# Kernel tuning notes

Measured on AMD Instinct MI355X. Metric: run time of the kernel, lower is better.

Reference implementation:

```python
import math, functools
import jax, jax.numpy as jnp
from jax import lax
import numpy as np

D_MODEL = 1024
BATCH = 16
SEQ = 256
DEPTH = 2
DEC_BATCH = 2
DEC_SEQ = 1024
PAST_LEN = 512

GRID_W = 64
MIX_W = D_MODEL
S5_W = D_MODEL // 4
S5_H = 16
S5_G = S5_W // S5_H
S5_P = 64
HG_W = D_MODEL // 4
HG_DK = 64
HG_DV = 64
HG_H = HG_W // HG_DK
HG_CHUNK = 16
NA_W = D_MODEL // 2
NA_D = 64
NA_H = NA_W // NA_D
NA_KH = 8
NA_KW = 16
Q_BLOCK = 128
D_FF = 4 * D_MODEL
IN_W = S5_W + 5 * HG_W + 3 * NA_W
EPS = 1e-6
NEG_INF = -1e30


def rms_norm(x, g):
    x32 = x.astype(jnp.float32)
    y = x32 * lax.rsqrt(jnp.mean(jnp.square(x32), axis=-1, keepdims=True) + EPS)
    return (y * g.astype(jnp.float32)).astype(x.dtype)


def _split_in(z):
    sizes = (S5_W, HG_W, HG_W, HG_W, HG_W, HG_W, NA_W, NA_W, NA_W)
    idx = np.cumsum(sizes)[:-1].tolist()
    return jnp.split(z, idx, axis=-1)


def _lin_rec_op(e1, e2):
    a1, b1 = e1
    a2, b2 = e2
    return a2 * a1, a2 * b1 + b2


def s5_mixer(u, l, P, s_init):
    B, L, _ = u.shape
    f32 = jnp.float32
    u32 = u.astype(f32)
    ug = u32.reshape(B, L, S5_G, S5_H).astype(jnp.complex64)
    y = P['s5_d'][l].astype(f32) * u32
    finals = []
    for d in range(2):
        a = lax.complex(P['s5_a_re'][l, d].astype(f32), P['s5_a_im'][l, d].astype(f32))
        dt = jnp.exp(P['s5_log_dt'][l, d].astype(f32))[:, None]
        a_bar = jnp.exp(a * dt)
        b_mat = lax.complex(P['s5_b_re'][l, d].astype(f32), P['s5_b_im'][l, d].astype(f32))
        b_bar = ((a_bar - 1.0) / a)[..., None] * b_mat
        c_mat = lax.complex(P['s5_c_re'][l, d].astype(f32), P['s5_c_im'][l, d].astype(f32))
        bu = jnp.einsum('blgh,gph->blgp', ug, b_bar)
        s0 = lax.complex(s_init[:, d, ..., 0].astype(f32), s_init[:, d, ..., 1].astype(f32))
        edge = L - 1 if d == 1 else 0
        bu = bu.at[:, edge].add(a_bar * s0)
        _, s = lax.associative_scan(_lin_rec_op, (jnp.broadcast_to(a_bar, bu.shape), bu),
                                    axis=1, reverse=(d == 1))
        y = y + jnp.real(jnp.einsum('blgp,ghp->blgh', s, c_mat)).reshape(B, L, S5_W)
        fin = s[:, edge]
        finals.append(jnp.stack([jnp.real(fin), jnp.imag(fin)], axis=-1))
    xg = jax.nn.gelu(y)
    out = xg * jax.nn.sigmoid(xg @ P['s5_w_glu'][l].astype(f32) + P['s5_b_glu'][l].astype(f32))
    return out.astype(u.dtype), jnp.stack(finals, axis=1)


def gla_chunked(q, k, v, logf, s0):
    B, L, H, dk = q.shape
    dv = v.shape[-1]
    nc = L // HG_CHUNK
    q, k, logf = (t.reshape(B, nc, HG_CHUNK, H, dk) for t in (q, k, logf))
    v = v.reshape(B, nc, HG_CHUNK, H, dv)
    b = jnp.cumsum(logf, axis=2)
    b_last = b[:, :, -1]
    causal = jnp.tril(jnp.ones((HG_CHUNK, HG_CHUNK), dtype=bool))[:, :, None, None]
    decay = jnp.exp(jnp.where(causal, b[:, :, :, None] - b[:, :, None], -jnp.inf))
    att = jnp.einsum('bntshd,bnthd,bnshd->bnhts', decay, q, k)
    o_intra = jnp.einsum('bnhts,bnshe->bnthe', att, v)
    k_to_end = k * jnp.exp(b_last[:, :, None] - b)
    kv = jnp.einsum('bnshd,bnshe->bnhde', k_to_end, v)

    def step(S, inp):
        dec, kv_c = inp
        return dec[..., None] * S + kv_c, S

    s_fin, s_start = lax.scan(step, s0, (jnp.swapaxes(jnp.exp(b_last), 0, 1), jnp.swapaxes(kv, 0, 1)))
    s_start = jnp.swapaxes(s_start, 0, 1)
    o_inter = jnp.einsum('bnthd,bnhde->bnthe', q * jnp.exp(b), s_start)
    return (o_intra + o_inter).reshape(B, L, H, dv), s_fin


def hgrn2_mixer(hq, hff, hfb, hi, hgate, l, P, s_init):
    B, L, _ = hq.shape
    f32 = jnp.float32
    lb_all = jnp.cumsum(jax.nn.softmax(P['hg_lb'].astype(f32), axis=0), axis=0)
    lb = (lb_all - lb_all[0])[l]
    shp = (B, L, HG_H, HG_DK)
    q = jax.nn.silu(hq.astype(f32)).reshape(shp)
    v = hi.astype(f32).reshape(B, L, HG_H, HG_DV)
    o = jnp.zeros((B, L, HG_H, HG_DV), f32)
    finals = []
    for d, zf in enumerate((hff, hfb)):
        f = (lb + (1.0 - lb) * jax.nn.sigmoid(zf.astype(f32))).reshape(shp)
        logf = jnp.log(f)
        k = 1.0 - f
        qd, kd, vd, lfd = q, k, v, logf
        if d == 1:
            qd, kd, vd, lfd = (jnp.flip(t, axis=1) for t in (qd, kd, vd, lfd))
        od, sd = gla_chunked(qd, kd, vd, lfd, s_init[:, d].astype(f32))
        if d == 1:
            od = jnp.flip(od, axis=1)
        o = o + od
        finals.append(sd)
    o = rms_norm(o, P['hg_norm'][l]).reshape(B, L, HG_W) * jax.nn.silu(hgate.astype(f32))
    return o.astype(hq.dtype), jnp.stack(finals, axis=1)


def ctx_attention(q, k, v):
    B, Lc, H, dh = q.shape
    nb = Lc // Q_BLOCK
    scale = dh ** -0.5
    qb = jnp.transpose(q.reshape(B, nb, Q_BLOCK, H, dh), (1, 0, 2, 3, 4))

    def blk(qi):
        s = jnp.einsum('bqhd,bkhd->bhqk', qi, k).astype(jnp.float32) * scale
        p = jax.nn.softmax(s, axis=-1).astype(v.dtype)
        return jnp.einsum('bhqk,bkhd->bqhd', p, v)

    o = lax.map(blk, qb)
    return jnp.transpose(o, (1, 0, 2, 3, 4)).reshape(B, Lc, H * dh)


def na_latent(q, k, v, k_ctx, v_ctx, rpb):
    B, L, H, dh = q.shape
    rows = L // GRID_W
    kh = min(NA_KH, rows)
    scale = dh ** -0.5
    qg = q.reshape(B, rows, GRID_W, H, dh)
    kg = k.reshape(B, rows, GRID_W, H, dh)
    vg = v.reshape(B, rows, GRID_W, H, dh)
    col = jnp.arange(GRID_W)
    c_start = jnp.clip(col - NA_KW // 2, 0, GRID_W - NA_KW)
    in_win = (col[None, :] >= c_start[:, None]) & (col[None, :] < c_start[:, None] + NA_KW)
    dc_idx = jnp.clip(col[None, :] - col[:, None] + NA_KW - 1, 0, 2 * NA_KW - 2)
    col_bias = rpb.astype(jnp.float32)[:, :, dc_idx]

    def one_row(r):
        r_start = jnp.clip(r - kh // 2, 0, rows - kh)
        q_r = lax.dynamic_index_in_dim(qg, r, axis=1, keepdims=False)
        k_r = lax.dynamic_slice_in_dim(kg, r_start, kh, axis=1)
        v_r = lax.dynamic_slice_in_dim(vg, r_start, kh, axis=1)
        dr_idx = r_start + jnp.arange(kh) - r + NA_KH - 1
        bias = jnp.transpose(col_bias[:, dr_idx], (0, 2, 1, 3))
        s_win = jnp.einsum('bqhd,bakhd->bhqak', q_r, k_r).astype(jnp.float32) * scale + bias
        s_win = jnp.where(in_win[:, None, :], s_win, NEG_INF)
        s_ctx = jnp.einsum('bqhd,bchd->bhqc', q_r, k_ctx).astype(jnp.float32) * scale
        s = jnp.concatenate([s_win.reshape(B, H, GRID_W, kh * GRID_W), s_ctx], axis=-1)
        p = jax.nn.softmax(s, axis=-1).astype(v.dtype)
        p_win = p[..., :kh * GRID_W].reshape(B, H, GRID_W, kh, GRID_W)
        p_ctx = p[..., kh * GRID_W:]
        return (jnp.einsum('bhqak,bakhd->bqhd', p_win, v_r)
                + jnp.einsum('bhqc,bchd->bqhd', p_ctx, v_ctx))

    o = lax.map(one_row, jnp.arange(rows))
    return jnp.transpose(o, (1, 0, 2, 3, 4)).reshape(B, L, H * dh)


def _ada(cvec, l, P):
    return jax.nn.silu(cvec) @ P['w_ada'][l] + P['b_ada'][l]


def _layer(x, m, l, P, s5_init, hg_init, na_fn):
    B, L, _ = x.shape
    sh1, sc1, g1, sh2, sc2, g2 = jnp.split(m, 6, axis=-1)
    h = rms_norm(x, P['norm_mix'][l]) * (1.0 + sc1) + sh1
    u, hq, hff, hfb, hi, hgate, nq, nk, nv = _split_in(h @ P['w_in'][l])
    y_s5, s5_fin = s5_mixer(u, l, P, s5_init)
    y_hg, hg_fin = hgrn2_mixer(hq, hff, hfb, hi, hgate, l, P, hg_init)
    k = nk.reshape(B, L, NA_H, NA_D)
    v = nv.reshape(B, L, NA_H, NA_D)
    y_na = na_fn(nq.reshape(B, L, NA_H, NA_D), k, v)
    mix = jnp.concatenate([y_s5, y_hg, y_na.astype(x.dtype)], axis=-1) @ P['w_out'][l]
    x = x + g1 * mix
    h2 = rms_norm(x, P['norm_mlp'][l]) * (1.0 + sc2) + sh2
    x = x + g2 * (jnp.square(jax.nn.relu(h2 @ P['w_mlp1'][l])) @ P['w_mlp2'][l])
    return x, k, v, s5_fin, hg_fin


def setup_inputs(seed: int = 0) -> dict:
    key = jax.random.key(seed)
    ks = iter(jax.random.split(key, 40))
    f32 = jnp.float32

    def nrm(shape, scale=1.0):
        return scale * jax.random.normal(next(ks), shape, f32)

    return {
        'x_prompt': nrm((BATCH, SEQ, D_MODEL)),
        'x_sample': nrm((DEC_BATCH, DEC_SEQ, D_MODEL)),
        'cache_k': nrm((DEC_BATCH, DEPTH, PAST_LEN, NA_H, NA_D)),
        'cache_v': nrm((DEC_BATCH, DEPTH, PAST_LEN, NA_H, NA_D)),
        'state_s5': nrm((DEC_BATCH, DEPTH, 2, S5_G, S5_P, 2), 0.5),
        'state_hgrn': nrm((DEC_BATCH, DEPTH, 2, HG_H, HG_DK, HG_DV), 0.5),
        'c': nrm((DEC_BATCH, D_MODEL)),
        'c_ctx': nrm((D_MODEL,)),
        'w_ada': nrm((DEPTH, D_MODEL, 6 * D_MODEL), 0.5 * D_MODEL ** -0.5),
        'b_ada': nrm((DEPTH, 6 * D_MODEL), 0.01),
        'norm_mix': 1.0 + nrm((DEPTH, D_MODEL), 0.01),
        'norm_mlp': 1.0 + nrm((DEPTH, D_MODEL), 0.01),
        'w_in': nrm((DEPTH, D_MODEL, IN_W), D_MODEL ** -0.5),
        'w_out': nrm((DEPTH, MIX_W, D_MODEL), MIX_W ** -0.5),
        's5_a_re': -0.5 + nrm((DEPTH, 2, S5_G, S5_P), 0.01),
        's5_a_im': jnp.pi * jnp.arange(S5_P, dtype=f32) + nrm((DEPTH, 2, S5_G, S5_P), 0.01),
        's5_b_re': nrm((DEPTH, 2, S5_G, S5_P, S5_H), (2 * S5_H) ** -0.5),
        's5_b_im': nrm((DEPTH, 2, S5_G, S5_P, S5_H), (2 * S5_H) ** -0.5),
        's5_c_re': nrm((DEPTH, 2, S5_G, S5_H, S5_P), S5_P ** -0.5),
        's5_c_im': nrm((DEPTH, 2, S5_G, S5_H, S5_P), S5_P ** -0.5),
        's5_log_dt': jax.random.uniform(next(ks), (DEPTH, 2, S5_G), f32,
                                        minval=math.log(1e-3), maxval=math.log(1e-1)),
        's5_d': nrm((DEPTH, S5_W)),
        's5_w_glu': nrm((DEPTH, S5_W, S5_W), S5_W ** -0.5),
        's5_b_glu': nrm((DEPTH, S5_W), 0.01),
        'hg_lb': nrm((DEPTH, HG_W)),
        'hg_norm': 1.0 + nrm((DEPTH, HG_DV), 0.01),
        'na_rpb': nrm((DEPTH, NA_H, 2 * NA_KH - 1, 2 * NA_KW - 1), 0.1),
        'w_mlp1': nrm((DEPTH, D_MODEL, D_FF), D_MODEL ** -0.5),
        'w_mlp2': nrm((DEPTH, D_FF, D_MODEL), D_FF ** -0.5),
        'norm_final': 1.0 + nrm((D_MODEL,), 0.01),
    }


def reference(x_prompt, x_sample, cache_k, cache_v, state_s5, state_hgrn, c, c_ctx,
              w_ada, b_ada, norm_mix, norm_mlp, w_in, w_out,
              s5_a_re, s5_a_im, s5_b_re, s5_b_im, s5_c_re, s5_c_im, s5_log_dt, s5_d, s5_w_glu, s5_b_glu,
              hg_lb, hg_norm, na_rpb, w_mlp1, w_mlp2, norm_final):
    P = dict(w_ada=w_ada, b_ada=b_ada, norm_mix=norm_mix, norm_mlp=norm_mlp, w_in=w_in, w_out=w_out,
             s5_a_re=s5_a_re, s5_a_im=s5_a_im, s5_b_re=s5_b_re, s5_b_im=s5_b_im,
             s5_c_re=s5_c_re, s5_c_im=s5_c_im, s5_log_dt=s5_log_dt, s5_d=s5_d,
             s5_w_glu=s5_w_glu, s5_b_glu=s5_b_glu, hg_lb=hg_lb, hg_norm=hg_norm,
             w_mlp1=w_mlp1, w_mlp2=w_mlp2)
# ... rest of the reference not shown
```

## Files before the change

kernel.hip:

```cpp
#include <hip/hip_runtime.h>
#include <hip/hip_cooperative_groups.h>
#include <cstdio>
#include <cstdint>
namespace cg = cooperative_groups;

#ifndef ONE_LAUNCH
#define ONE_LAUNCH 1
#endif

typedef unsigned short bf16_t;
typedef short bf16x8 __attribute__((ext_vector_type(8)));
typedef float f32x4 __attribute__((ext_vector_type(4)));
typedef unsigned u32x4 __attribute__((ext_vector_type(4)));
typedef unsigned u32x2 __attribute__((ext_vector_type(2)));
typedef float f32x2 __attribute__((ext_vector_type(2)));

#define NTOK 6144
#define NCTX 4096
#define NPHASE 23

struct Params {
  const float *x_prompt, *x_sample, *cache_k, *cache_v, *state_s5, *state_hgrn, *c, *c_ctx;
  const float *w_ada, *b_ada, *norm_mix, *norm_mlp, *w_in, *w_out;
  const float *s5_a_re, *s5_a_im, *s5_b_re, *s5_b_im, *s5_c_re, *s5_c_im, *s5_log_dt, *s5_d, *s5_w_glu, *s5_b_glu;
  const float *hg_lb, *hg_norm, *na_rpb, *w_mlp1, *w_mlp2, *norm_final;
  float* out;
  bf16_t *wt_in, *wt_out, *wt_m1, *wt_m2, *wt_glu;
  float *adap, *mod, *uedge;
  bf16_t* z;
  bf16_t *h, *mix, *hid, *xg, *ckb, *cvb;
  float2 *apow, *bbar;
  float* ktab;
  bf16_t *atab, *wtab, *bts5;
  float* E;
  float *kv, *gdec, *sst, *obuf, *pbuf;
  unsigned* bar;
  int use_cg, pad_;
};

typedef const __attribute__((address_space(4))) Params& PRef;
typedef const __attribute__((address_space(4))) Params* PPtr;

#define OUT_CK 6291456
#define OUT_CV 10485760
#define OUT_S5 14680064
#define OUT_HG 14811136

__device__ __forceinline__ int otid() { int t = (int)__builtin_amdgcn_workitem_id_x(); asm volatile("" : "+v"(t)); return t; }
typedef __bf16 bf16x2_native __attribute__((ext_vector_type(2)));
typedef float f32x2_cv __attribute__((ext_vector_type(2)));
__device__ __forceinline__ unsigned pack2(float a, float b) {
  const f32x2_cv v = {a, b};
  return __builtin_bit_cast(unsigned, __builtin_convertvector(v, bf16x2_native));
}
__device__ __forceinline__ bf16_t f2bf(float f) { return __builtin_bit_cast(bf16_t, (__bf16)f); }
__device__ __forceinline__ float bf2f(bf16_t b) { return __uint_as_float(((unsigned)b) << 16); }
__device__ __forceinline__ float sigmoid_(float x) { return 1.f / (1.f + __expf(-x)); }
__device__ __forceinline__ float silu_(float x) { return x * sigmoid_(x); }
__device__ __forceinline__ float gelu_tanh(float y) {
  float t = 0.7978845608028654f * (y + 0.044715f * y * y * y);
  float th = 1.f - 2.f / (__expf(2.f * t) + 1.f);
  return 0.5f * y * (1.f + th);
}
__device__ __forceinline__ float wave_sum(float v) {
#pragma unroll
  for (int o = 32; o > 0; o >>= 1) v += __shfl_xor(v, o);
  return v;
}
__device__ __forceinline__ int variant_of(int n) { return n < NCTX ? 0 : 1 + ((n - NCTX) >> 10); }
__device__ __forceinline__ float lbv(PRef P, int l, int c) {
  if (l == 0) return 0.f;
  float x0 = P.hg_lb[c], x1 = P.hg_lb[256 + c];
  return 1.f / (1.f + __expf(x0 - x1));
}

__device__ __forceinline__ size_t blk_off(int r, int k, int K) {
  return ((size_t)(r >> 7) * (size_t)(K >> 5) + (size_t)(k >> 5)) * 4096 + (size_t)((r & 127) * 32 + (k & 31));
}
template <int NI = 4, bool HOT = false, bool PERM = false, class Epi>
__device__ __forceinline__ void gemm_tile(const bf16_t* __restrict__ A, const bf16_t* __restrict__ B, int nk,
                                          char* lds, Epi epi) {
  const int tid = otid(), lane = tid & 63, w = tid >> 6, wr = w >> 1, wc = w & 1, fr = lane & 15, fq = lane >> 4;
  constexpr int NB = NI / 2;
  f32x4 acc[4][NI];
#pragma unroll
  for (int i = 0; i < 4; ++i)
#pragma unroll
    for (int j = 0; j < NI; ++j) acc[i][j] = (f32x4){0.f, 0.f, 0.f, 0.f};
  u32x4 ra[2], rb[NB];
  const int wsw = (0x1320 >> ((((tid >> 2) >> 2) & 3) * 4)) & 3;
  const int loff0 = (tid >> 2) * 64 + (((tid & 3) ^ wsw) << 4);
  const int rsw = (0x1320 >> (((fr >> 2) & 3) * 4)) & 3;
  const int aoff = (wr * 64 + fr) * 64 + ((fq ^ rsw) << 4);
  const int boff = 8192 + (wc * (16 * NI) + fr) * 64 + ((fq ^ rsw) << 4);
  const bf16_t* Ap = A + tid * 8;
  const bf16_t* Bp = B + tid * 8;
#define GT_LOAD()                                                                          \
  {                                                                                        \
    _Pragma("unroll") for (int i = 0; i < 2; ++i) ra[i] = *(const u32x4*)(Ap + 2048 * i);  \
    _Pragma("unroll") for (int i = 0; i < NB; ++i) rb[i] = *(const u32x4*)(Bp + 2048 * i); \
  }
#define GT_STORE(buf_)                                                                                         \
  {                                                                                                            \
    _Pragma("unroll") for (int i = 0; i < 2; ++i) *(u32x4*)(lds + (buf_) * 16384 + loff0 + 4096 * i) = ra[i];  \
    _Pragma("unroll") for (int i = 0; i < NB; ++i) *(u32x4*)(lds + (buf_) * 16384 + 8192 + loff0 + 4096 * i) = rb[i]; \
  }
  __syncthreads();
  GT_LOAD();
  GT_STORE(0);
  if (nk > 1) { if (!HOT) { Ap += 4096; Bp += 4096; } GT_LOAD(); }
  __syncthreads();
  for (int kt = 0; kt < nk; ++kt) {
    const int cur = kt & 1;
    if (kt + 1 < nk) GT_STORE(cur ^ 1);
    if (kt + 2 < nk) { if (!HOT) { Ap += 4096; Bp += 4096; } GT_LOAD(); }
    __builtin_amdgcn_sched_barrier(0);
    {
      const char* sb = lds + cur * 16384;
      bf16x8 af[4], bfr[NI];
#pragma unroll
      for (int mi = 0; mi < 4; ++mi) af[mi] = *(const bf16x8*)(sb + aoff + 1024 * mi);
#pragma unroll
      for (int ni = 0; ni < NI; ++ni) bfr[ni] = *(const bf16x8*)(sb + boff + 1024 * ni);
#pragma unroll
      for (int mi = 0; mi < 4; ++mi)
#pragma unroll
        for (int ni = 0; ni < NI; ++ni)
          acc[mi][ni] = __builtin_amdgcn_mfma_f32_16x16x32_bf16(bfr[ni], af[mi], acc[mi][ni], 0, 0, 0);
    }
    __syncthreads();
  }
  if constexpr (PERM) {
#pragma unroll
    for (int mi = 0; mi < 4; ++mi)
#pragma unroll
      for (int k = 0; k < NI / 2; ++k) epi(wr * 64 + mi * 16 + fr, wc * (16 * NI) + k * 32 + fq * 8, acc[mi][2 * k], acc[mi][2 * k + 1]);
  } else {
#pragma unroll
    for (int mi = 0; mi < 4; ++mi)
#pragma unroll
      for (int ni = 0; ni < NI; ++ni) epi(wr * 64 + mi * 16 + fr, wc * (16 * NI) + ni * 16 + fq * 4, acc[mi][ni]);
  }
}

__device__ void transpose_tile(const float* __restrict__ src, bf16_t* __restrict__ dst, int K, int N, int t, char* lds) {
  float* T = (float*)lds;
  const int tid = otid();
  const int ntn = N >> 6, kt = t / ntn, nt = t % ntn;
  __syncthreads();
#pragma unroll
  for (int i = 0; i < 4; ++i) {
    const int idx = tid + 256 * i, kr = idx >> 4, n4 = idx & 15;
    const float4 v = *(const float4*)(src + (size_t)(kt * 64 + kr) * N + nt * 64 + n4 * 4);
    T[kr * 65 + n4 * 4 + 0] = v.x; T[kr * 65 + n4 * 4 + 1] = v.y; T[kr * 65 + n4 * 4 + 2] = v.z; T[kr * 65 + n4 * 4 + 3] = v.w;
  }
  __syncthreads();
#pragma unroll
  for (int i = 0; i < 2; ++i) {
    const int idx = tid + 256 * i, n = idx >> 3, kc = idx & 7;
    uint4 o;
    o.x = pack2(T[(kc * 8 + 0) * 65 + n], T[(kc * 8 + 1) * 65 + n]);
    o.y = pack2(T[(kc * 8 + 2) * 65 + n], T[(kc * 8 + 3) * 65 + n]);
    o.z = pack2(T[(kc * 8 + 4) * 65 + n], T[(kc * 8 + 5) * 65 + n]);
    o.w = pack2(T[(kc * 8 + 6) * 65 + n], T[(kc * 8 + 7) * 65 + n]);
    const int cfull = nt * 64 + n, c32 = cfull & 31, rho = ((c32 >> 2) & 1) * 16 + (c32 >> 3) * 4 + (c32 & 3);
    *(uint4*)(dst + blk_off((cfull & ~31) + rho, kt * 64 + kc * 8, K)) = o;
  }
}

__device__ void ada_unit(PRef P, int u, char* lds) {
  float* sv = (float*)lds;
  const int tid = otid();
  const int l = u / 384, r = u % 384, jb = r / 16, ks = r % 16;
  __syncthreads();
  if (tid < 192) {
    const int v = tid >> 6, k = ks * 64 + (tid & 63);
    const float cv = (v == 0) ? P.c_ctx[k] : P.c[(v - 1) * 1024 + k];
    sv[tid] = silu_(cv);
  }
  __syncthreads();
  const int j = jb * 256 + tid;
  const float* wp = P.w_ada + ((size_t)l * 1024 + ks * 64) * 6144 + j;
  float a0 = 0.f, a1 = 0.f, a2 = 0.f;
#pragma unroll 8
  for (int k = 0; k < 64; ++k) {
    const float wv = wp[(size_t)k * 6144];
    a0 += sv[k] * wv; a1 += sv[64 + k] * wv; a2 += sv[128 + k] * wv;
  }
  if (ks == 0) { const float bj = P.b_ada[l * 6144 + j]; a0 += bj; a1 += bj; a2 += bj; }
  float* mp = P.mod + (size_t)(l * 3) * 6144 + j;
  __hip_atomic_fetch_add(mp, a0, __ATOMIC_RELAXED, __HIP_MEMORY_SCOPE_AGENT);
  __hip_atomic_fetch_add(mp + 6144, a1, __ATOMIC_RELAXED, __HIP_MEMORY_SCOPE_AGENT);
  __hip_atomic_fetch_add(mp + 2 * 6144, a2, __ATOMIC_RELAXED, __HIP_MEMORY_SCOPE_AGENT);
}

__device__ void s5pre_unit(PRef P, int u, char* lds) {
  float2* apw = (float2*)lds;
  float2* bb = apw + 64 * 33;
  float2* cc = bb + 64 * 16;
  const int tid = otid();
  const int ldg = u >> 2, part = u & 3;
  __syncthreads();
  {
    const int p = tid & 63, q = tid >> 6;
    const float are = P.s5_a_re[ldg * 64 + p], aim = P.s5_a_im[ldg * 64 + p];
    const float dt = expf(P.s5_log_dt[ldg]);
    for (int k = q; k < 10; k += 4) {
      const int tau = (k < 8) ? part * 8 + k : (k == 8 ? 1 : 32);
// ... 238 lines not shown
  }
}

__device__ void win_phase(PRef P, int l, char* lds) {
  for (int u = blockIdx.x; u < 48 * 24; u += gridDim.x) {
    const int mt = u / 24, nt = u % 24, m0 = mt * 128, n0 = nt * 128;
    gemm_tile<4, false, true>(P.h + blk_off(m0, 0, 1024), P.wt_in + (size_t)l * 3072 * 1024 + blk_off(n0, 0, 1024), 32, lds,
      [&](int rl, int cl, f32x4 v, f32x4 w2) {
        const int n = m0 + rl, c = n0 + cl;
        u32x4 zo; zo.x = pack2(v[0], v[1]); zo.y = pack2(v[2], v[3]); zo.z = pack2(w2[0], w2[1]); zo.w = pack2(w2[2], w2[3]);
        *(u32x4*)(P.z + (size_t)n * 3072 + c) = zo;
        if (c < 256) {
          if (n < NCTX && ((n & 255) == 0 || (n & 255) == 255)) {
            float* ue = P.uedge + (size_t)((n >> 8) * 2 + ((n & 255) ? 1 : 0)) * 256 + c;
            *(f32x4*)ue = v; *(f32x4*)(ue + 4) = w2;
          }
          const int g = c >> 4;
          *(u32x4*)(P.bts5 + (size_t)g * 256 * 768 + blk_off(n >> 5, (n & 31) * 16 + (c & 15), 768)) = zo;
        }
        if (c >= 2048 && n < NCTX) {
          const int b = n >> 8, t = n & 255;
          float* dst = P.out + (c < 2560 ? OUT_CK : OUT_CV) + ((size_t)((b * 2 + l) * 256 + t)) * 512 + ((c - 2048) & 511);
          *(f32x4*)dst = v; *(f32x4*)(dst + 4) = w2;
        }
      });
  }
}

template <bool DUMMY = false>
__device__ void wout_phase(PRef P, int l, char* lds) {
  for (int u = blockIdx.x; u < 48 * 16; u += gridDim.x) {
    const int mt = u / 16, nt = u % 16, m0 = mt * 128, n0 = nt * 64;
    gemm_tile<2, false, true>(P.mix + blk_off(m0, 0, 1024), P.wt_out + (size_t)l * 1024 * 1024 + blk_off(n0, 0, 1024), 32, lds,
      [&](int rl, int cl, f32x4 v, f32x4 w2) {
        const int n = m0 + rl, c = n0 + cl;
        const float* gp = P.mod + ((size_t)(l * 3 + variant_of(n))) * 6144 + 2048 + c;
        f32x4* xp = (f32x4*)((DUMMY ? P.kv : P.out) + (size_t)n * 1024 + c);
        const f32x4* xs = (l == 0) ? (const f32x4*)((n < NCTX ? P.x_prompt + (size_t)n * 1024 : P.x_sample + (size_t)(n - NCTX) * 1024) + c) : xp;
        const f32x4 x0 = xs[0], x1 = xs[1];
        xp[0] = x0 + *(const f32x4*)gp * v; xp[1] = x1 + *(const f32x4*)(gp + 4) * w2;
      });
  }
}

__device__ void mlp1_phase(PRef P, int l, char* lds) {
  for (int u = blockIdx.x; u < 48 * 32; u += gridDim.x) {
    const int mt = u / 32, nt = u % 32, m0 = mt * 128, n0 = nt * 128;
    gemm_tile<4, false, true>(P.h + blk_off(m0, 0, 1024), P.wt_m1 + (size_t)l * 4096 * 1024 + blk_off(n0, 0, 1024), 32, lds,
      [&](int rl, int cl, f32x4 v, f32x4 w2) {
        const int n = m0 + rl, c = n0 + cl;
        const f32x4 z4 = (f32x4){0.f, 0.f, 0.f, 0.f};
        const f32x4 a = __builtin_elementwise_max(v, z4), b = __builtin_elementwise_max(w2, z4);
        const f32x4 aa = a * a, bb = b * b;
        u32x4 o; o.x = pack2(aa[0], aa[1]); o.y = pack2(aa[2], aa[3]); o.z = pack2(bb[0], bb[1]); o.w = pack2(bb[2], bb[3]);
        *(u32x4*)(P.hid + blk_off(n, c, 4096)) = o;
      });
  }
}

template <bool HOT>
__device__ void mlp1_dummy_phase(PRef P, int l, char* lds) {
  for (int u = blockIdx.x; u < 48 * 32; u += gridDim.x) {
    const int mt = u / 32, nt = u % 32, m0 = mt * 128, n0 = nt * 128;
    gemm_tile<4, HOT>(P.h + blk_off(m0, 0, 1024), P.wt_m1 + (size_t)l * 4096 * 1024 + blk_off(n0, 0, 1024), 32, lds,
      [&](int rl, int cl, f32x4 v) {
        if (v[0] == 12345.678f) P.kv[rl * 128 + cl] = v[1];
      });
  }
}

template <bool DUMMY = false>
__device__ void mlp2_phase(PRef P, int l, char* lds) {
  for (int u = blockIdx.x; u < 48 * 8 * 2; u += gridDim.x) {
    const int ks = u & 1, t = u >> 1, mt = t / 8, nt = t % 8, m0 = mt * 128, n0 = nt * 128;
    gemm_tile<4, false, true>(P.hid + blk_off(m0, ks * 2048, 4096), P.wt_m2 + (size_t)l * 1024 * 4096 + blk_off(n0, ks * 2048, 4096), 64, lds,
      [&](int rl, int cl, f32x4 v, f32x4 w2) {
        const int n = m0 + rl, c = n0 + cl;
        const float* gp = P.mod + ((size_t)(l * 3 + variant_of(n))) * 6144 + 5120 + c;
        const f32x4 g0 = *(const f32x4*)gp, g1 = *(const f32x4*)(gp + 4);
        if (ks == 0) {
          f32x4* xp = (f32x4*)((DUMMY ? P.kv : P.out) + (size_t)n * 1024 + c);
          const f32x4 x0 = xp[0], x1 = xp[1];
          xp[0] = x0 + g0 * v; xp[1] = x1 + g1 * w2;
        } else {
          f32x4* pp = (f32x4*)((DUMMY ? P.kv : P.pbuf) + (size_t)n * 1024 + c);
          pp[0] = g0 * v; pp[1] = g1 * w2;
        }
      });
  }
}

__device__ void s5e_unit(PRef P, int l, int u, char* lds) {
  const int g = u >> 2, mt = (u >> 1) & 1, nt = u & 1;
  gemm_tile(P.bts5 + (size_t)g * 256 * 768 + blk_off(nt * 128, 0, 768), P.wtab + (size_t)(l * 16 + g) * 256 * 512 + blk_off(mt * 128, 0, 512), 16, lds,
    [&](int rl, int cl, f32x4 v) {
      const int col = nt * 128 + rl, m = mt * 128 + cl;
      if (col < 192) *(f32x4*)(P.E + ((size_t)(g * 192 + col)) * 256 + m) = v;
    });
}

__device__ void s5y_unit(PRef P, int l, int u, char* lds) {
  const int g = u >> 4, mt = (u >> 1) & 7, nt = u & 1;
  gemm_tile<2>(P.bts5 + (size_t)g * 256 * 768 + blk_off(nt * 128, 0, 768), P.atab + (size_t)(l * 16 + g) * 512 * 768 + blk_off(mt * 64, 0, 768), 24, lds,
    [&](int rl, int cl, f32x4 v) {
      const int col = nt * 128 + rl, m = mt * 64 + cl;
      if (col < 192) {
        const int i = m >> 4, hh = m & 15, n = col * 32 + i;
        uint2 o; o.x = pack2(gelu_tanh(v[0]), gelu_tanh(v[1])); o.y = pack2(gelu_tanh(v[2]), gelu_tanh(v[3]));
        *(uint2*)(P.xg + blk_off(n, g * 16 + hh, 256)) = o;
      }
    });
}

__device__ void glu_unit(PRef P, int l, int u, char* lds) {
  {
    const int mt = u >> 1, nt = u & 1, m0 = mt * 128, n0 = nt * 128;
    gemm_tile<4, false, true>(P.xg + blk_off(m0, 0, 256), P.wt_glu + (size_t)l * 256 * 256 + blk_off(n0, 0, 256), 8, lds,
      [&](int rl, int cl, f32x4 v, f32x4 w2) {
        const int n = m0 + rl, c = n0 + cl;
        const u32x4 xv = *(const u32x4*)(P.xg + blk_off(n, c, 256));
        const float* bp = P.s5_b_glu + l * 256 + c;
        const f32x4 b0 = *(const f32x4*)bp, b1 = *(const f32x4*)(bp + 4);
        u32x4 o;
        o.x = pack2(bf2f((bf16_t)(xv.x & 0xffff)) * sigmoid_(v[0] + b0[0]), bf2f((bf16_t)(xv.x >> 16)) * sigmoid_(v[1] + b0[1]));
        o.y = pack2(bf2f((bf16_t)(xv.y & 0xffff)) * sigmoid_(v[2] + b0[2]), bf2f((bf16_t)(xv.y >> 16)) * sigmoid_(v[3] + b0[3]));
        o.z = pack2(bf2f((bf16_t)(xv.z & 0xffff)) * sigmoid_(w2[0] + b1[0]), bf2f((bf16_t)(xv.z >> 16)) * sigmoid_(w2[1] + b1[1]));
        o.w = pack2(bf2f((bf16_t)(xv.w & 0xffff)) * sigmoid_(w2[2] + b1[2]), bf2f((bf16_t)(xv.w >> 16)) * sigmoid_(w2[3] + b1[3]));
        *(u32x4*)(P.mix + blk_off(n, c, 1024)) = o;
      });
  }
}

__device__ void attn_unit(PRef P, int l, int unit, char* lds) {
  char* Ks = lds;
  bf16_t* Vt = (bf16_t*)(lds + 8192);
  float* rpbS = (float*)(lds + 8192 + 64 * 68 * 2);
  const int tid = otid(), lane = tid & 63, w = tid >> 6, fr = lane & 15, fq = lane >> 4;
  const bool lat = unit < 256;
  int b, h, qrow0, ntiles, r = 0, r_start = 0;
  if (lat) { b = unit >> 7; h = (unit >> 4) & 7; r = unit & 15; qrow0 = NCTX + b * 1024 + r * 64; ntiles = 16; r_start = min(max(r - 4, 0), 8); }
  else { const int v = unit - 256; b = v >> 5; h = (v >> 2) & 7; qrow0 = b * 256 + (v & 3) * 64; ntiles = 4; }
  __syncthreads();
  if (lat) for (int i = tid; i < 465; i += 256) rpbS[i] = P.na_rpb[(size_t)((l * 8 + h) * 15) * 31 + i];
  bf16x8 qf[2];
  {
    const bf16_t* zq = P.z + (size_t)(qrow0 + w * 16 + fr) * 3072 + 1536 + h * 64;
#pragma unroll
    for (int ks = 0; ks < 2; ++ks) {
      const bf16x8 a = *(const bf16x8*)(zq + ks * 32 + fq * 8);
#pragma unroll
      for (int j = 0; j < 8; ++j) qf[ks][j] = (short)f2bf(bf2f((bf16_t)a[j]) * 0.125f);
    }
  }
  const int bandw = __builtin_amdgcn_readfirstlane(min(max(w * 16 - 8, 0), 32));
  float m = -INFINITY, lsum = 0.f;
  f32x4 o[4];
#pragma unroll
  for (int i = 0; i < 4; ++i) o[i] = (f32x4){0.f, 0.f, 0.f, 0.f};
  u32x4 kr[2], vr[2];
#define ATT_LOAD_TILE(t_)                                                                                              \
  {                                                                                                                    \
    const int tt = (t_);                                                                                               \
    const bf16_t* kp; const bf16_t* vp; int ld;                                                                        \
    if (lat && tt < 8) {                            \
      const size_t base = ((size_t)((b * 2 + l) * 512 + tt * 64)) * 512 + h * 64;                                      \
      kp = P.ckb + base; vp = P.cvb + base; ld = 512;                                                                  \
    } else {                                                            \
      const int row0 = lat ? (NCTX + b * 1024 + (r_start + tt - 8) * 64) : (b * 256 + tt * 64);                        \
      kp = P.z + (size_t)row0 * 3072 + 2048 + h * 64; vp = kp + 512; ld = 3072;                                        \
    }                                                                                                                  \
    _Pragma("unroll") for (int i = 0; i < 2; ++i) {                                                                    \
      const int c = tid + 256 * i, key = c >> 3, ch = c & 7;                                                           \
      kr[i] = *(const u32x4*)(kp + (size_t)key * ld + ch * 8);                                                         \
      vr[i] = *(const u32x4*)(vp + (size_t)key * ld + ch * 8);                                                         \
    }                                                                                                                  \
  }
  ATT_LOAD_TILE(0);
  for (int t = 0; t < ntiles; ++t) {
    __syncthreads();
#pragma unroll
    for (int i = 0; i < 2; ++i) {
      const int c = tid + 256 * i, key = c >> 3, ch = c & 7;
      *(u32x4*)(Ks + key * 128 + ((ch ^ ((key >> 1) & 7)) << 4)) = kr[i];
      const u32x4 vb = vr[i];
#pragma unroll
      for (int e = 0; e < 4; ++e) {
        Vt[(ch * 8 + 2 * e) * 68 + key] = (bf16_t)(vb[e] & 0xffffu);
        Vt[(ch * 8 + 2 * e + 1) * 68 + key] = (bf16_t)(vb[e] >> 16);
      }
    }
    __syncthreads();
    if (t + 1 < ntiles) ATT_LOAD_TILE(t + 1);
    __builtin_amdgcn_sched_barrier(0);
    const bool win = lat && t >= 8;
    const int band = win ? bandw : 0;
    const int nkt = win ? 2 : 4;
    f32x4 s[4];
#pragma unroll
    for (int kt = 0; kt < 4; ++kt) {
      if (kt < nkt) {
        s[kt] = (f32x4){0.f, 0.f, 0.f, 0.f};
        const int key = band + kt * 16 + fr;
#pragma unroll
        for (int ks = 0; ks < 2; ++ks) {
          const bf16x8 a = *(const bf16x8*)(Ks + key * 128 + (((ks * 4 + fq) ^ ((key >> 1) & 7)) << 4));
          s[kt] = __builtin_amdgcn_mfma_f32_16x16x32_bf16(a, qf[ks], s[kt], 0, 0, 0);
        }
      } else {
        s[kt] = (f32x4){-1e30f, -1e30f, -1e30f, -1e30f};
      }
    }
    if (win) {
      const int dr = r_start + (t - 8) - r + 7;
      const int qc = w * 16 + fr;
      const int cs = min(max(qc - 8, 0), 48);
#pragma unroll
      for (int kt = 0; kt < 2; ++kt)
#pragma unroll
        for (int rr = 0; rr < 4; ++rr) {
          const int kc = band + kt * 16 + fq * 4 + rr;
          const bool in = (kc >= cs) && (kc < cs + 16);
          const int dc = min(max(kc - qc + 15, 0), 30);
          s[kt][rr] = in ? s[kt][rr] + rpbS[dr * 31 + dc] : -1e30f;
        }
    }
    float mx = -INFINITY;
#pragma unroll
    for (int kt = 0; kt < 4; ++kt)
#pragma unroll
      for (int rr = 0; rr < 4; ++rr) mx = fmaxf(mx, s[kt][rr]);
    mx = fmaxf(mx, __shfl_xor(mx, 16));
    mx = fmaxf(mx, __shfl_xor(mx, 32));
    const float mn = fmaxf(m, mx);
    const float alpha = __expf(m - mn);
    float ps = 0.f;
#pragma unroll
    for (int kt = 0; kt < 4; ++kt)
#pragma unroll
      for (int rr = 0; rr < 4; ++rr) { s[kt][rr] = __expf(s[kt][rr] - mn); ps += s[kt][rr]; }
    ps += __shfl_xor(ps, 16);
    ps += __shfl_xor(ps, 32);
    lsum = lsum * alpha + ps;
    m = mn;
#pragma unroll
    for (int i = 0; i < 4; ++i) o[i] = o[i] * alpha;
#pragma unroll
    for (int c = 0; c < 2; ++c) {
      if (2 * c >= nkt) continue;
      const bf16x8 pb = __builtin_bit_cast(bf16x8, (u32x4){pack2(s[2 * c][0], s[2 * c][1]), pack2(s[2 * c][2], s[2 * c][3]),
                                                             pack2(s[2 * c + 1][0], s[2 * c + 1][1]), pack2(s[2 * c + 1][2], s[2 * c + 1][3])});
#pragma unroll
      for (int dt = 0; dt < 4; ++dt) {
        const int d = dt * 16 + fr;
        const u32x2 lo = *(const u32x2*)(Vt + d * 68 + band + (2 * c) * 16 + fq * 4);
        const u32x2 hi = *(const u32x2*)(Vt + d * 68 + band + (2 * c + 1) * 16 + fq * 4);
        const u32x4 avu = (u32x4){lo.x, lo.y, hi.x, hi.y};
        o[dt] = __builtin_amdgcn_mfma_f32_16x16x32_bf16(__builtin_bit_cast(bf16x8, avu), pb, o[dt], 0, 0, 0);
      }
    }
  }
  const float inv = 1.f / lsum;
#pragma unroll
  for (int dt = 0; dt < 4; ++dt) {
    uint2 ov; ov.x = pack2(o[dt][0] * inv, o[dt][1] * inv); ov.y = pack2(o[dt][2] * inv, o[dt][3] * inv);
    *(uint2*)(P.mix + blk_off(qrow0 + w * 16 + fr, 512 + h * 64 + dt * 16 + fq * 4, 1024)) = ov;
  }
}

__device__ void hgrn_a_unit(PRef P, int l, int unit, char* lds) {
  float* fS = (float*)lds;
  float* vS = fS + 4096;
  const int tid = otid(), dv = tid & 63, q4 = tid >> 6;
  const int mc = unit >> 3, h = (unit >> 1) & 3, d = unit & 1, n0 = mc * 64;
  const int zfcol = (d == 0 ? 512 : 768) + h * 64;
  __syncthreads();
#pragma unroll 4
  for (int e = 0; e < 16; ++e) {
    const int idx = tid + 256 * e, s = idx >> 6, ch = idx & 63;
    const bf16_t* zrow = P.z + (size_t)(n0 + s) * 3072;
    const float lb = lbv(P, l, h * 64 + ch);
    fS[idx] = lb + (1.f - lb) * sigmoid_(bf2f(zrow[zfcol + ch]));
    vS[idx] = bf2f(zrow[1024 + h * 64 + ch]);
  }
  __syncthreads();
  f32x2 S[8];
#pragma unroll
  for (int j = 0; j < 8; ++j) S[j] = (f32x2){0.f, 0.f};
  for (int i = 0; i < 64; ++i) {
    const int s = d ? 63 - i : i;
    const float vv = vS[s * 64 + dv];
    const f32x2 vv2 = (f32x2){vv, vv};
#pragma unroll
    for (int j = 0; j < 8; ++j) {
      const f32x2 fv = *(const f32x2*)(fS + s * 64 + q4 * 16 + 2 * j);
      S[j] = fv * (S[j] - vv2) + vv2;
    }
  }
#pragma unroll
  for (int j = 0; j < 8; ++j) {
    P.kv[((size_t)unit * 64 + q4 * 16 + 2 * j) * 64 + dv] = S[j][0];
    P.kv[((size_t)unit * 64 + q4 * 16 + 2 * j + 1) * 64 + dv] = S[j][1];
  }
  if (tid < 64) {
    float g = 1.f;
    for (int s = 0; s < 64; ++s) g *= fS[s * 64 + tid];
    P.gdec[unit * 64 + tid] = g;
  }
}

__device__ void hgrn_b_unit(PRef P, int l, int unit, char* lds) {
  float* fS = (float*)lds;
  float* qS = fS + 1024;
  float* vS = qS + 1024;
  float* opart = vS + 1024;
  const int tid = otid(), dv = tid & 63, q4 = tid >> 6;
  const int mc = unit >> 3, h = (unit >> 1) & 3, d = unit & 1, n0 = mc * 64;
  f32x2 S[8];
#pragma unroll
  for (int j = 0; j < 8; ++j) {
    S[j][0] = P.sst[((size_t)unit * 64 + q4 * 16 + 2 * j) * 64 + dv];
    S[j][1] = P.sst[((size_t)unit * 64 + q4 * 16 + 2 * j + 1) * 64 + dv];
  }
  const int zfcol = (d == 0 ? 512 : 768) + h * 64;
  float rf[4], rq[4], rv[4], rlb[4];
#pragma unroll
  for (int e = 0; e < 4; ++e) rlb[e] = lbv(P, l, h * 64 + ((tid + 256 * e) & 63));
#define HG_LOAD(sub_)                                                                              \
  _Pragma("unroll") for (int e = 0; e < 4; ++e) {                                                  \
    const int idx = tid + 256 * e, i = idx >> 6, ch = idx & 63, tl = (sub_) * 16 + i, s = d ? 63 - tl : tl; \
    const bf16_t* zrow = P.z + (size_t)(n0 + s) * 3072;                                           \
    rf[e] = bf2f(zrow[zfcol + ch]); rq[e] = bf2f(zrow[256 + h * 64 + ch]); rv[e] = bf2f(zrow[1024 + h * 64 + ch]);  \
  }
  HG_LOAD(0);
  for (int sub = 0; sub < 4; ++sub) {
    __syncthreads();
#pragma unroll
    for (int e = 0; e < 4; ++e) {
      const int idx = tid + 256 * e;
      fS[idx] = rlb[e] + (1.f - rlb[e]) * sigmoid_(rf[e]);
      qS[idx] = silu_(rq[e]);
      vS[idx] = rv[e];
    }
    __syncthreads();
    if (sub + 1 < 4) HG_LOAD(sub + 1);
    __builtin_amdgcn_sched_barrier(0);
    for (int i = 0; i < 16; ++i) {
      f32x2 po = (f32x2){0.f, 0.f};
      const float vv = vS[i * 64 + dv];
      const f32x2 vv2 = (f32x2){vv, vv};
#pragma unroll
      for (int j = 0; j < 8; ++j) {
        const f32x2 fv = *(const f32x2*)(fS + i * 64 + q4 * 16 + 2 * j);
        const f32x2 qv = *(const f32x2*)(qS + i * 64 + q4 * 16 + 2 * j);
        S[j] = fv * (S[j] - vv2) + vv2;
        po = S[j] * qv + po;
      }
      opart[(q4 * 16 + i) * 64 + dv] = po[0] + po[1];
    }
    __syncthreads();
#pragma unroll
    for (int e = 0; e < 4; ++e) {
      const int idx = tid + 256 * e, i = idx >> 6, dvv = idx & 63, tl = sub * 16 + i, s = d ? 63 - tl : tl;
      const float sum = opart[(0 * 16 + i) * 64 + dvv] + opart[(1 * 16 + i) * 64 + dvv] + opart[(2 * 16 + i) * 64 + dvv] + opart[(3 * 16 + i) * 64 + dvv];
      P.obuf[((size_t)d * NTOK + n0 + s) * 256 + h * 64 + dvv] = sum;
    }
  }
}

template <bool OUT>
__device__ void hgrn_mfma_unit(PRef P, int l, int su, char* lds) {
  const int tid = otid(), lane = tid & 63, w = tid >> 6, fr = lane & 15, fq = lane >> 4;
  const int mc = su >> 3, h = (su >> 1) & 3, d = su & 1, n0 = mc * 64;
  const int zfcol = (d == 0 ? 512 : 768) + h * 64;
  __syncthreads();
  {
    const int sub = w;
    char* wl = lds + sub * 10752;
    bf16_t* qa = (bf16_t*)wl;
    bf16_t* qs = qa + 1024;
    bf16_t* ka = qs + 1024;
    bf16_t* kT = ka + 1024;
    bf16_t* vT = kT + 1024;
    float* gS = (float*)(vT + 1024);
    const float lb = lbv(P, l, h * 64 + lane);
    float bc[16], kk[16], vv[16], qq[16];
#pragma unroll
    for (int i = 0; i < 16; ++i) {
      const int tl = sub * 16 + i, st = d ? 63 - tl : tl;
      const bf16_t* zrow = P.z + (size_t)(n0 + st) * 3072;
      kk[i] = bf2f(zrow[zfcol + lane]);
      vv[i] = bf2f(zrow[1024 + h * 64 + lane]);
      if (OUT) qq[i] = bf2f(zrow[256 + h * 64 + lane]);
    }
    {
      float run = 0.f;
#pragma unroll
      for (int i = 0; i < 16; ++i) {
        const float f = lb + (1.f - lb) * sigmoid_(kk[i]);
        run += __logf(f);
        bc[i] = run;
        kk[i] = 1.f - f;
      }
    }
    const float bmid = bc[7], bend = bc[15];
    gS[lane] = __expf(bend);
    {
      u32x4 p0, p1;
      p0.x = pack2(kk[0] * __expf(bend - bc[0]), kk[1] * __expf(bend - bc[1]));
// ... 210 lines not shown
}
__device__ void mixb_phase(PRef P, int l, char* lds) {
  for (int u = blockIdx.x; u < 768 + 256; u += gridDim.x) {
    if (u < 768) hgrn_mfma_unit<true>(P, l, u, lds);
    else s5y_unit(P, l, u - 768, lds);
  }
}
__device__ void gluc_phase(PRef P, int l, char* lds) {
  for (int u = blockIdx.x; u < 96; u += gridDim.x) glu_unit(P, l, u, lds);
  hgrn_c_all(P, l);
}

#define XB_TMO      128
#define XB_XCNT(j)  (256  + 64 * (j))
#define XB_XSUB(j)  (1280 + 64 * (j))
#define XB_XGEN(j)  (2304 + 64 * (j))
#define XB_TOP      3328
#define XB_TOPGEN   3392
#define XCD_BAR_WORDS 3456
#define XB_SPIN_CAP (1u << 18)
#define LAS __attribute__((address_space(3)))
__device__ __forceinline__ unsigned xb_ld(unsigned* p)              { return __hip_atomic_load(p, __ATOMIC_RELAXED, __HIP_MEMORY_SCOPE_AGENT); }
__device__ __forceinline__ unsigned xb_add(unsigned* p, unsigned v) { return __hip_atomic_fetch_add(p, v, __ATOMIC_RELAXED, __HIP_MEMORY_SCOPE_AGENT); }
__device__ __forceinline__ unsigned xb_xcc_id() { return (unsigned)__builtin_amdgcn_s_getreg((3 << 11) | 20) & 0xFu; }
#define XB_SPIN(cond, bar) do { unsigned _sp = 0; while (cond) { __builtin_amdgcn_s_sleep(1); \
    if ((++_sp & 255u) == 0u) { if (xb_ld(&(bar)[XB_TMO])) break; if (_sp > XB_SPIN_CAP) { atomicAdd(&(bar)[XB_TMO], 1u); break; } } } } while (0)
struct XcdBarrier { unsigned* bar; unsigned x; volatile LAS unsigned* st; };
__device__ __forceinline__ XcdBarrier xcd_barrier_post(unsigned* bar, volatile LAS unsigned* st) {
    XcdBarrier b; b.bar = bar; b.x = xb_xcc_id(); b.st = st;
    if (threadIdx.x == 0) (void)xb_add(&bar[XB_XCNT(b.x)], 1u);
    return b;
}
__device__ __forceinline__ void xcd_barrier_complete(unsigned* bar, unsigned x, unsigned& nloc, unsigned& nx) {
    const unsigned G = gridDim.x * gridDim.y * gridDim.z;
    unsigned sum, cnt, mine, sp = 0u;
    for (;;) {
        sum = 0u; cnt = 0u; mine = 0u;
#pragma unroll
        for (unsigned j = 0; j < 16; ++j) { const unsigned c = xb_ld(&bar[XB_XCNT(j)]); sum += c; cnt += (c > 0u) ? 1u : 0u; mine = (j == x) ? c : mine; }
        if (sum == G) break;
        __builtin_amdgcn_s_sleep(1);
        if ((++sp & 255u) == 0u) { if (xb_ld(&bar[XB_TMO])) break; if (sp > XB_SPIN_CAP) { atomicAdd(&bar[XB_TMO], 1u); break; } }
    }
    nloc = mine > 0u ? mine : 1u; nx = cnt > 0u ? cnt : 1u;
}
template <bool INV>
__device__ __forceinline__ void xcd_barrier(const XcdBarrier& b) {
    asm volatile("s_waitcnt vmcnt(0)" ::: "memory");
    __syncthreads();
    if (threadIdx.x == 0) {
        unsigned* bar = b.bar;
        __builtin_amdgcn_s_waitcnt(0);
        unsigned nloc = b.st[0], nx = b.st[1];
        if (nloc == 0u) { xcd_barrier_complete(bar, b.x, nloc, nx); b.st[0] = nloc; b.st[1] = nx; }
        const unsigned old = xb_add(&bar[XB_XSUB(b.x)], 1u);
        const unsigned gen = old / nloc;
        if (old + 1u == (gen + 1u) * nloc) {
            __builtin_amdgcn_fence(__ATOMIC_RELEASE, "agent");
            asm volatile("s_waitcnt vmcnt(0)" ::: "memory");
            const unsigned og = xb_add(&bar[XB_TOP], 1u);
            const unsigned tg = og / nx;
            if (og + 1u == (tg + 1u) * nx) xb_add(&bar[XB_TOPGEN], 1u);
            else XB_SPIN(xb_ld(&bar[XB_TOPGEN]) == tg, bar);
            if (INV) __builtin_amdgcn_fence(__ATOMIC_ACQUIRE, "agent");
            xb_add(&bar[XB_XGEN(b.x)], 1u);
            asm volatile("s_waitcnt vmcnt(0)" ::: "memory");
        } else {
            XB_SPIN(xb_ld(&bar[XB_XGEN(b.x)]) == gen, bar);
            if (INV) __builtin_amdgcn_fence(__ATOMIC_ACQUIRE, "agent");
            asm volatile("s_waitcnt vmcnt(0)" ::: "memory");
        }
    }
    __syncthreads();
}

template <int S>
__device__ __forceinline__ void run_step(PRef P, int l, char* lds) {
  if constexpr (S == 0) phase0a(P, lds);
  else if constexpr (S == 1) phase0b(P);
  else if constexpr (S == 2) normmod_phase(P, l, 0);
  else if constexpr (S == 3) win_phase(P, l, lds);
  else if constexpr (S == 4) mixa_phase(P, l, lds);
  else if constexpr (S == 5) carry_phase(P, l);
  else if constexpr (S == 6) mixb_phase(P, l, lds);
  else if constexpr (S == 7) gluc_phase(P, l, lds);
  else if constexpr (S == 8) wout_phase(P, l, lds);
  else if constexpr (S == 9) normmod_phase(P, l, 1);
  else if constexpr (S == 10) mlp1_phase(P, l, lds);
  else if constexpr (S == 11) mlp2_phase(P, l, lds);
  else if constexpr (S == 13) mlp2_phase<true>(P, l, lds);
  else if constexpr (S == 15) mlp1_dummy_phase<true>(P, l, lds);
  else if constexpr (S == 16) mlp1_dummy_phase<false>(P, l, lds);
  else if constexpr (S == 14) wout_phase<true>(P, l, lds);
  else final_phase(P);
}

#if ONE_LAUNCH
__device__ __forceinline__ PPtr kparams() {
  PPtr pp = (PPtr)__builtin_amdgcn_kernarg_segment_ptr();
  asm volatile("" : "+s"(pp));
  return pp;
}
#define RUN(S_, l_) run_step<S_>(*kparams(), l_, lds)
__global__ void __launch_bounds__(256, 3) mega(Params Pv) {
  __shared__ __attribute__((aligned(16))) char lds[45056];
  __shared__ uint4 xb_words;
  if (threadIdx.x == 0) xb_words = make_uint4(0u, 0u, 0u, 0u);
  __syncthreads();
  (void)xcd_barrier_post(kparams()->bar, (volatile LAS unsigned*)&xb_words);
#define GSYNC_(INV_) do { XcdBarrier xb_; xb_.bar = kparams()->bar; xb_.x = xb_xcc_id(); xb_.st = (volatile LAS unsigned*)&xb_words; xcd_barrier<INV_>(xb_); } while (0)
#define GSYNC() GSYNC_(false)
#define GSYNCI() GSYNC_(true)
  RUN(0, 0);
  if (kparams()->use_cg) cg::this_grid().sync();
  GSYNC();
#pragma nounroll
  for (int l = 0; l < 2; ++l) {
    RUN(2, l); GSYNC();
    RUN(3, l); GSYNCI();
    RUN(4, l); GSYNC();
    RUN(5, l); GSYNC();
    RUN(6, l); GSYNC();
    RUN(7, l); GSYNC();
    RUN(8, l); GSYNC();
    RUN(9, l); GSYNC();
    RUN(10, l); GSYNCI();
    RUN(11, l); GSYNC();
  }
  RUN(12, 0);
}
#else
template <int S>
__global__ void __launch_bounds__(256, 2) step_kernel(Params Pv, int l) {
  __shared__ __attribute__((aligned(16))) char lds[45056];
  run_step<S>(*(PPtr)__builtin_amdgcn_kernarg_segment_ptr(), l, lds);
}
#endif

extern "C" void kernel_launch(void* const* d_in, const int* in_sizes, int n_in, void* d_out, int out_size, void* d_ws, size_t ws_size,
                              hipStream_t stream) {
  Params P{};
  const float** pin = (const float**)&P;
  for (int i = 0; i < 30; ++i) pin[i] = (const float*)d_in[i];
  P.out = (float*)d_out;
  char* ws = (char*)d_ws;
  size_t off = 0;
  auto alloc = [&](size_t bytes) { char* p = ws + off; off += (bytes + 255) & ~(size_t)255; return p; };
  P.wt_in = (bf16_t*)alloc((size_t)2 * 3072 * 1024 * 2);
  P.wt_out = (bf16_t*)alloc((size_t)2 * 1024 * 1024 * 2);
  P.wt_m1 = (bf16_t*)alloc((size_t)2 * 4096 * 1024 * 2);
  P.wt_m2 = (bf16_t*)alloc((size_t)2 * 4096 * 1024 * 2);
  P.wt_glu = (bf16_t*)alloc((size_t)2 * 256 * 256 * 2);
  P.adap = (float*)alloc((size_t)2 * 16 * 3 * 6144 * 4);
  P.mod = (float*)alloc((size_t)2 * 3 * 6144 * 4);
  P.uedge = (float*)alloc((size_t)16 * 2 * 256 * 4);
  P.z = (bf16_t*)alloc((size_t)NTOK * 4096 * 2);
  P.hid = P.z;
  P.h = (bf16_t*)alloc((size_t)NTOK * 1024 * 2);
  P.mix = (bf16_t*)alloc((size_t)NTOK * 1024 * 2);
  P.xg = (bf16_t*)alloc((size_t)NTOK * 256 * 2);
  P.ckb = (bf16_t*)alloc((size_t)2 * 2 * 512 * 512 * 2);
  P.cvb = (bf16_t*)alloc((size_t)2 * 2 * 512 * 512 * 2);
  P.apow = (float2*)alloc((size_t)64 * 64 * 33 * 8);
  P.bbar = (float2*)alloc((size_t)64 * 64 * 16 * 8);
  P.ktab = (float*)alloc((size_t)64 * 8192 * 4);
  P.atab = (bf16_t*)alloc((size_t)32 * 512 * 768 * 2);
  P.wtab = (bf16_t*)alloc((size_t)32 * 256 * 512 * 2);
  P.bts5 = (bf16_t*)alloc((size_t)16 * 256 * 768 * 2);
  P.E = (float*)alloc((size_t)16 * 256 * 192 * 4);
  P.kv = (float*)alloc((size_t)768 * 4096 * 4);
  P.gdec = (float*)alloc((size_t)768 * 64 * 4);
  P.sst = (float*)alloc((size_t)768 * 4096 * 4);
  P.obuf = (float*)alloc((size_t)2 * NTOK * 256 * 4);
  P.pbuf = P.kv;
  P.bar = (unsigned*)alloc((size_t)XCD_BAR_WORDS * 4);
  if (off > ws_size) { fprintf(stderr, "workspace too small: need %zu have %zu\n", off, ws_size); return; }

#if ONE_LAUNCH
  static int grid_blocks = 0;
  if (!grid_blocks) {
    int dev = 0, cus = 0, per_cu = 0;
    (void)hipGetDevice(&dev);
    (void)hipDeviceGetAttribute(&cus, hipDeviceAttributeMultiprocessorCount, dev);
    (void)hipOccupancyMaxActiveBlocksPerMultiprocessor(&per_cu, mega, 256, 0);
    if (per_cu < 1) per_cu = 1;
    if (per_cu > 4) per_cu = 4;
    grid_blocks = cus * per_cu;
  }
  (void)hipMemsetAsync(P.bar, 0, (size_t)XCD_BAR_WORDS * 4, stream);
  (void)hipMemsetAsync(P.mod, 0, (size_t)2 * 3 * 6144 * 4, stream);
  void* args[] = {&P};
  hipError_t e = hipLaunchCooperativeKernel((void*)mega, dim3(grid_blocks), dim3(256), args, 0, stream);
  if (e != hipSuccess) fprintf(stderr, "cooperative launch failed: %s (grid %d)\n", hipGetErrorString(e), grid_blocks);
#else
  const int grid_blocks = 512;
  step_kernel<0><<<grid_blocks, 256, 0, stream>>>(P, 0);
  step_kernel<1><<<grid_blocks, 256, 0, stream>>>(P, 0);
  for (int l = 0; l < 2; ++l) {
    step_kernel<2><<<grid_blocks, 256, 0, stream>>>(P, l);
    step_kernel<3><<<grid_blocks, 256, 0, stream>>>(P, l);
    step_kernel<4><<<grid_blocks, 256, 0, stream>>>(P, l);
    step_kernel<5><<<grid_blocks, 256, 0, stream>>>(P, l);
    step_kernel<6><<<grid_blocks, 256, 0, stream>>>(P, l);
    step_kernel<7><<<grid_blocks, 256, 0, stream>>>(P, l);
    step_kernel<8><<<grid_blocks, 256, 0, stream>>>(P, l);
    step_kernel<9><<<grid_blocks, 256, 0, stream>>>(P, l);
    step_kernel<10><<<grid_blocks, 256, 0, stream>>>(P, l);
    step_kernel<11><<<grid_blocks, 256, 0, stream>>>(P, l);
  }
  step_kernel<12><<<grid_blocks, 256, 0, stream>>>(P, 0);
#endif
}
```

Before: 824.6 us.

## Drop banded attention skip, use software bf16 rounding, merge memsets

Replaces the native bf16 conversion with a manual round-to-nearest-even bit routine. It removes the banded key-tile skip in the latent window tiles, so all four key sub-tiles are computed and masked. It also moves the mod buffer next to the barrier words so that a single memset clears both. The memset merge removes one launch. The other two changes add MFMA work and ALU instructions in the attention inner loop.

```diff
diff --git a/kernel.hip b/kernel.hip
--- a/kernel.hip
+++ b/kernel.hip
@@ -47,13 +47,12 @@
 #define OUT_HG 14811136
 
 __device__ __forceinline__ int otid() { int t = (int)__builtin_amdgcn_workitem_id_x(); asm volatile("" : "+v"(t)); return t; }
-typedef __bf16 bf16x2_native __attribute__((ext_vector_type(2)));
-typedef float f32x2_cv __attribute__((ext_vector_type(2)));
-__device__ __forceinline__ unsigned pack2(float a, float b) {
-  const f32x2_cv v = {a, b};
-  return __builtin_bit_cast(unsigned, __builtin_convertvector(v, bf16x2_native));
-}
-__device__ __forceinline__ bf16_t f2bf(float f) { return __builtin_bit_cast(bf16_t, (__bf16)f); }
+__device__ __forceinline__ bf16_t f2bf(float f) {
+  unsigned u = __float_as_uint(f);
+  u += 0x7fffu + ((u >> 16) & 1u);
+  return (bf16_t)(u >> 16);
+}
+__device__ __forceinline__ unsigned pack2(float a, float b) { return (unsigned)f2bf(a) | ((unsigned)f2bf(b) << 16); }
 __device__ __forceinline__ float bf2f(bf16_t b) { return __uint_as_float(((unsigned)b) << 16); }
 __device__ __forceinline__ float sigmoid_(float x) { return 1.f / (1.f + __expf(-x)); }
 __device__ __forceinline__ float silu_(float x) { return x * sigmoid_(x); }
@@ -598,7 +597,6 @@
       for (int j = 0; j < 8; ++j) qf[ks][j] = (short)f2bf(bf2f((bf16_t)a[j]) * 0.125f);
     }
   }
-  const int bandw = __builtin_amdgcn_readfirstlane(min(max(w * 16 - 8, 0), 32));
   float m = -INFINITY, lsum = 0.f;
   f32x4 o[4];
 #pragma unroll
@@ -638,33 +636,26 @@
     __syncthreads();
     if (t + 1 < ntiles) ATT_LOAD_TILE(t + 1);
     __builtin_amdgcn_sched_barrier(0);
-    const bool win = lat && t >= 8;
-    const int band = win ? bandw : 0;
-    const int nkt = win ? 2 : 4;
     f32x4 s[4];
 #pragma unroll
     for (int kt = 0; kt < 4; ++kt) {
-      if (kt < nkt) {
-        s[kt] = (f32x4){0.f, 0.f, 0.f, 0.f};
-        const int key = band + kt * 16 + fr;
-#pragma unroll
-        for (int ks = 0; ks < 2; ++ks) {
-          const bf16x8 a = *(const bf16x8*)(Ks + key * 128 + (((ks * 4 + fq) ^ ((key >> 1) & 7)) << 4));
-          s[kt] = __builtin_amdgcn_mfma_f32_16x16x32_bf16(a, qf[ks], s[kt], 0, 0, 0);
-        }
-      } else {
-        s[kt] = (f32x4){-1e30f, -1e30f, -1e30f, -1e30f};
-      }
-    }
-    if (win) {
+      s[kt] = (f32x4){0.f, 0.f, 0.f, 0.f};
+      const int key = kt * 16 + fr;
+#pragma unroll
+      for (int ks = 0; ks < 2; ++ks) {
+        const bf16x8 a = *(const bf16x8*)(Ks + key * 128 + (((ks * 4 + fq) ^ ((key >> 1) & 7)) << 4));
+        s[kt] = __builtin_amdgcn_mfma_f32_16x16x32_bf16(a, qf[ks], s[kt], 0, 0, 0);
+      }
+    }
+    if (lat && t >= 8) {
       const int dr = r_start + (t - 8) - r + 7;
       const int qc = w * 16 + fr;
       const int cs = min(max(qc - 8, 0), 48);
 #pragma unroll
-      for (int kt = 0; kt < 2; ++kt)
+      for (int kt = 0; kt < 4; ++kt)
 #pragma unroll
         for (int rr = 0; rr < 4; ++rr) {
-          const int kc = band + kt * 16 + fq * 4 + rr;
+          const int kc = kt * 16 + fq * 4 + rr;
           const bool in = (kc >= cs) && (kc < cs + 16);
           const int dc = min(max(kc - qc + 15, 0), 30);
           s[kt][rr] = in ? s[kt][rr] + rpbS[dr * 31 + dc] : -1e30f;
@@ -692,14 +683,14 @@
     for (int i = 0; i < 4; ++i) o[i] = o[i] * alpha;
 #pragma unroll
     for (int c = 0; c < 2; ++c) {
-      if (2 * c >= nkt) continue;
-      const bf16x8 pb = __builtin_bit_cast(bf16x8, (u32x4){pack2(s[2 * c][0], s[2 * c][1]), pack2(s[2 * c][2], s[2 * c][3]),
-                                                             pack2(s[2 * c + 1][0], s[2 * c + 1][1]), pack2(s[2 * c + 1][2], s[2 * c + 1][3])});
+      bf16x8 pb;
+      pb[0] = (short)f2bf(s[2 * c][0]); pb[1] = (short)f2bf(s[2 * c][1]); pb[2] = (short)f2bf(s[2 * c][2]); pb[3] = (short)f2bf(s[2 * c][3]);
+      pb[4] = (short)f2bf(s[2 * c + 1][0]); pb[5] = (short)f2bf(s[2 * c + 1][1]); pb[6] = (short)f2bf(s[2 * c + 1][2]); pb[7] = (short)f2bf(s[2 * c + 1][3]);
 #pragma unroll
       for (int dt = 0; dt < 4; ++dt) {
         const int d = dt * 16 + fr;
-        const u32x2 lo = *(const u32x2*)(Vt + d * 68 + band + (2 * c) * 16 + fq * 4);
-        const u32x2 hi = *(const u32x2*)(Vt + d * 68 + band + (2 * c + 1) * 16 + fq * 4);
+        const u32x2 lo = *(const u32x2*)(Vt + d * 68 + (2 * c) * 16 + fq * 4);
+        const u32x2 hi = *(const u32x2*)(Vt + d * 68 + (2 * c + 1) * 16 + fq * 4);
         const u32x4 avu = (u32x4){lo.x, lo.y, hi.x, hi.y};
         o[dt] = __builtin_amdgcn_mfma_f32_16x16x32_bf16(__builtin_bit_cast(bf16x8, avu), pb, o[dt], 0, 0, 0);
       }
@@ -1216,7 +1207,6 @@
   P.wt_m2 = (bf16_t*)alloc((size_t)2 * 4096 * 1024 * 2);
   P.wt_glu = (bf16_t*)alloc((size_t)2 * 256 * 256 * 2);
   P.adap = (float*)alloc((size_t)2 * 16 * 3 * 6144 * 4);
-  P.mod = (float*)alloc((size_t)2 * 3 * 6144 * 4);
   P.uedge = (float*)alloc((size_t)16 * 2 * 256 * 4);
   P.z = (bf16_t*)alloc((size_t)NTOK * 4096 * 2);
   P.hid = P.z;
@@ -1238,6 +1228,8 @@
   P.obuf = (float*)alloc((size_t)2 * NTOK * 256 * 4);
   P.pbuf = P.kv;
   P.bar = (unsigned*)alloc((size_t)XCD_BAR_WORDS * 4);
+  P.mod = (float*)alloc((size_t)2 * 3 * 6144 * 4);
+  const size_t zero_bytes = (size_t)((char*)P.mod - (char*)P.bar) + (size_t)2 * 3 * 6144 * 4;
   if (off > ws_size) { fprintf(stderr, "workspace too small: need %zu have %zu\n", off, ws_size); return; }
 
 #if ONE_LAUNCH
@@ -1251,8 +1243,7 @@
     if (per_cu > 4) per_cu = 4;
     grid_blocks = cus * per_cu;
   }
-  (void)hipMemsetAsync(P.bar, 0, (size_t)XCD_BAR_WORDS * 4, stream);
-  (void)hipMemsetAsync(P.mod, 0, (size_t)2 * 3 * 6144 * 4, stream);
+  (void)hipMemsetAsync(P.bar, 0, zero_bytes, stream);
   void* args[] = {&P};
   hipError_t e = hipLaunchCooperativeKernel((void*)mega, dim3(grid_blocks), dim3(256), args, 0, stream);
   if (e != hipSuccess) fprintf(stderr, "cooperative launch failed: %s (grid %d)\n", hipGetErrorString(e), grid_blocks);
```

After: 813.0 us. No clear change (-1.4%).
